# Performance work log

Hardware: AMD Instinct MI355X
Metric: run time of the kernel (lower is better)

The kernel has to match this reference:

```python
import jax, jax.numpy as jnp
from jax import lax
import numpy as np

D_MODEL = 1024
BATCH = 2
SEQ = 8192
DEPTH = 2

D_FF = 2816
N_HEADS = 16
N_KV_GROUPS = 2
HEADS_PER_GROUP = N_HEADS // N_KV_GROUPS
HEAD_DIM = 64
CMP_LEN = 32
CMP_STRIDE = 16
CMP_HIDDEN = 256
SEL_LEN = 64
N_SELECT = 16
WINDOW = 512
Q_BLOCK = 128
POOL_WINDOWS = (2, 4, 8, 16)
POOL_GROUP_DIM = 128
POOL_WIDTH = len(POOL_WINDOWS) * POOL_GROUP_DIM
N_BRANCHES = 2
Q_WIDTH = N_HEADS * HEAD_DIM
KV_WIDTH = N_KV_GROUPS * HEAD_DIM
N_NSA_GATES = 3 * N_HEADS
IN_SPLITS = (Q_WIDTH, KV_WIDTH, KV_WIDTH, KV_WIDTH, KV_WIDTH, KV_WIDTH, KV_WIDTH,
             N_NSA_GATES, POOL_WIDTH, N_BRANCHES * D_MODEL)
IN_WIDTH = sum(IN_SPLITS)
RMS_EPS = 1e-6
ALIBI_MAX_BIAS = 8.0


def rmsnorm(x, g):
    xf = x.astype(jnp.float32)
    y = xf * lax.rsqrt(jnp.mean(xf * xf, axis=-1, keepdims=True) + RMS_EPS)
    return (y * g.astype(jnp.float32)).astype(x.dtype)


def swiglu(x, w_gate, w_up, w_down):
    return (jax.nn.silu(x @ w_gate) * (x @ w_up)) @ w_down


def masked_softmax(s, mask):
    s = jnp.where(mask, s.astype(jnp.float32), -1e30)
    s = s - jnp.max(s, axis=-1, keepdims=True)
    p = jnp.where(mask, jnp.exp(s), 0.0)
    return p / jnp.maximum(jnp.sum(p, axis=-1, keepdims=True), 1e-30)


def alibi_slopes():
    h = jnp.arange(1, N_HEADS + 1, dtype=jnp.float32)
    m = jnp.exp2(-ALIBI_MAX_BIAS * h / N_HEADS)
    return m.reshape(N_KV_GROUPS, HEADS_PER_GROUP)


def multiscale_pool(u, w_group, scale):
    B, T, _ = u.shape
    n_g = len(POOL_WINDOWS)
    uf = u.astype(jnp.float32)
    cs = jnp.cumsum(uf, axis=1)
    pos = jnp.arange(T, dtype=jnp.float32)
    outs = []
    for gi, w in enumerate(POOL_WINDOWS):
        c = cs[..., gi * POOL_GROUP_DIM:(gi + 1) * POOL_GROUP_DIM]
        lag = jnp.pad(c, ((0, 0), (w, 0), (0, 0)))[:, :T]
        cnt = jnp.minimum(pos + 1.0, float(w))[None, :, None]
        outs.append((c - lag) / cnt)
    pooled = jnp.stack(outs, axis=2)
    delta = (pooled - uf.reshape(B, T, n_g, POOL_GROUP_DIM)).astype(u.dtype)
    mixed = jnp.einsum('btgc,gcd->btgd', delta, w_group).reshape(B, T, POOL_WIDTH)
    return mixed * scale


def compress_tokens(kv, pos_emb, w1, w2):
    B, T = kv.shape[:2]
    n_cmp = (T - CMP_LEN) // CMP_STRIDE + 1
    idx = jnp.arange(n_cmp)[:, None] * CMP_STRIDE + jnp.arange(CMP_LEN)[None, :]
    blocks = kv[:, idx] + pos_emb[None, None, :, None, :]
    blocks = blocks.transpose(0, 1, 3, 2, 4).reshape(B, n_cmp, N_KV_GROUPS, CMP_LEN * HEAD_DIM)
    return jax.nn.gelu(blocks @ w1) @ w2


def cmp_to_sel_overlap(T):
    n_cmp = (T - CMP_LEN) // CMP_STRIDE + 1
    n_sel = T // SEL_LEN
    cs = np.arange(n_cmp)[:, None] * CMP_STRIDE
    ss = np.arange(n_sel)[None, :] * SEL_LEN
    ov = np.clip(np.minimum(cs + CMP_LEN, ss + SEL_LEN) - np.maximum(cs, ss), 0, None) / CMP_LEN
    return jnp.asarray(ov, dtype=jnp.float32)


def nsa_attention(q, k_cmp, v_cmp, k_slc, v_slc, k_win, v_win, gates):
    B, T = q.shape[:2]
    n_cmp = k_cmp.shape[1]
    n_sel = T // SEL_LEN
    n_top = min(N_SELECT, n_sel)
    slopes = alibi_slopes()[None, :, :, None, None]
    overlap = cmp_to_sel_overlap(T)
    cmp_end = jnp.arange(n_cmp) * CMP_STRIDE + CMP_LEN - 1
    kb = k_slc.reshape(B, n_sel, SEL_LEN, N_KV_GROUPS, HEAD_DIM).transpose(0, 3, 1, 2, 4)
    vb = v_slc.reshape(B, n_sel, SEL_LEN, N_KV_GROUPS, HEAD_DIM).transpose(0, 3, 1, 2, 4)
    kw_pad = jnp.pad(k_win, ((0, 0), (WINDOW, 0), (0, 0), (0, 0)))
    vw_pad = jnp.pad(v_win, ((0, 0), (WINDOW, 0), (0, 0), (0, 0)))
    gather = jax.vmap(jax.vmap(lambda blk, ix: blk[ix]))
    sel_ids = jnp.arange(n_sel)
    n_sel_keys = n_top * SEL_LEN

    def query_block(c):
        q0 = c * Q_BLOCK
        t = q0 + jnp.arange(Q_BLOCK)
        qc = lax.dynamic_slice_in_dim(q, q0, Q_BLOCK, axis=1)
        gc = lax.dynamic_slice_in_dim(gates, q0, Q_BLOCK, axis=1)

        dist_c = (t[:, None] - cmp_end[None, :]).astype(jnp.float32)
        s = jnp.einsum('bqghd,bngd->bghqn', qc, k_cmp) - slopes * dist_c
        p_cmp = masked_softmax(s, dist_c >= 0)
        o_cmp = jnp.einsum('bghqn,bngd->bqghd', p_cmp.astype(v_cmp.dtype), v_cmp)

        score = jnp.einsum('bghqn,nj->bgqj', p_cmp, overlap)
        cur = t // SEL_LEN
        valid = sel_ids[None, :] * SEL_LEN <= t[:, None]
        forced = valid & ((sel_ids[None, :] == 0) | (sel_ids[None, :] == cur[:, None])
                          | (sel_ids[None, :] == cur[:, None] - 1))
        score = jnp.where(forced, jnp.inf, jnp.where(valid, score, -jnp.inf))
        _, idx = lax.top_k(score, n_top)
        ks = gather(kb, idx).reshape(B, N_KV_GROUPS, Q_BLOCK, n_sel_keys, HEAD_DIM)
        vs = gather(vb, idx).reshape(B, N_KV_GROUPS, Q_BLOCK, n_sel_keys, HEAD_DIM)
        kpos = (idx[..., None] * SEL_LEN + jnp.arange(SEL_LEN)).reshape(B, N_KV_GROUPS, Q_BLOCK, n_sel_keys)
        dist_s = (t[None, None, :, None] - kpos)[:, :, None]
        s = jnp.einsum('bqghd,bgqkd->bghqk', qc, ks) - slopes * dist_s.astype(jnp.float32)
        p = masked_softmax(s, dist_s >= 0)
        o_slc = jnp.einsum('bghqk,bgqkd->bqghd', p.astype(vs.dtype), vs)

        kw = lax.dynamic_slice_in_dim(kw_pad, q0, WINDOW + Q_BLOCK, axis=1)
        vw = lax.dynamic_slice_in_dim(vw_pad, q0, WINDOW + Q_BLOCK, axis=1)
        wpos = q0 - WINDOW + jnp.arange(WINDOW + Q_BLOCK)
        dist_w = t[:, None] - wpos[None, :]
        mask_w = (dist_w >= 0) & (dist_w < WINDOW) & (wpos[None, :] >= 0)
        s = jnp.einsum('bqghd,bkgd->bghqk', qc, kw) - slopes * dist_w.astype(jnp.float32)
        p = masked_softmax(s, mask_w)
        o_win = jnp.einsum('bghqk,bkgd->bqghd', p.astype(vw.dtype), vw)

        return gc[..., 0:1] * o_cmp + gc[..., 1:2] * o_slc + gc[..., 2:3] * o_win

    out = lax.map(query_block, jnp.arange(T // Q_BLOCK))
    return out.transpose(1, 0, 2, 3, 4, 5).reshape(B, T, N_HEADS * HEAD_DIM)


def setup_inputs(seed: int = 0) -> dict:
    key = jax.random.key(seed)
    ks = jax.random.split(key, 24)

    def dense(k, shape, fan_in):
        return jax.random.normal(k, shape, jnp.float32) * (fan_in ** -0.5)

    def gain(k, shape):
        return 1.0 + 0.01 * jax.random.normal(k, shape, jnp.float32)

    L = DEPTH
    return {
        "x": jax.random.normal(ks[0], (BATCH, SEQ, D_MODEL), jnp.float32),
        "ffn1_norm": gain(ks[1], (L, D_MODEL)),
        "ffn1_w_gate": dense(ks[2], (L, D_MODEL, D_FF), D_MODEL),
        "ffn1_w_up": dense(ks[3], (L, D_MODEL, D_FF), D_MODEL),
        "ffn1_w_down": dense(ks[4], (L, D_FF, D_MODEL), D_FF),
        "mix_norm": gain(ks[5], (L, D_MODEL)),
        "w_in": dense(ks[6], (L, D_MODEL, IN_WIDTH), D_MODEL),
        "cmp_pos": 0.1 * jax.random.normal(ks[7], (L, CMP_LEN, HEAD_DIM), jnp.float32),
        "cmp_k_w1": dense(ks[8], (L, CMP_LEN * HEAD_DIM, CMP_HIDDEN), CMP_LEN * HEAD_DIM),
        "cmp_k_w2": dense(ks[9], (L, CMP_HIDDEN, HEAD_DIM), CMP_HIDDEN),
        "cmp_v_w1": dense(ks[10], (L, CMP_LEN * HEAD_DIM, CMP_HIDDEN), CMP_LEN * HEAD_DIM),
        "cmp_v_w2": dense(ks[11], (L, CMP_HIDDEN, HEAD_DIM), CMP_HIDDEN),
        "pool_w": dense(ks[12], (L, len(POOL_WINDOWS), POOL_GROUP_DIM, POOL_GROUP_DIM), POOL_GROUP_DIM),
        "pool_scale": 1.0 + 0.1 * jax.random.normal(ks[13], (L, POOL_WIDTH), jnp.float32),
        "w_branch_pool": dense(ks[14], (L, POOL_WIDTH, D_MODEL), POOL_WIDTH),
        "w_branch_nsa": dense(ks[15], (L, Q_WIDTH, D_MODEL), Q_WIDTH),
        "w_out": dense(ks[16], (L, D_MODEL, D_MODEL), D_MODEL),
        "ffn2_norm": gain(ks[17], (L, D_MODEL)),
        "ffn2_w_gate": dense(ks[18], (L, D_MODEL, D_FF), D_MODEL),
        "ffn2_w_up": dense(ks[19], (L, D_MODEL, D_FF), D_MODEL),
        "ffn2_w_down": dense(ks[20], (L, D_FF, D_MODEL), D_FF),
        "final_norm": gain(ks[21], (D_MODEL,)),
    }


def reference(x, ffn1_norm, ffn1_w_gate, ffn1_w_up, ffn1_w_down, mix_norm, w_in, cmp_pos,
              cmp_k_w1, cmp_k_w2, cmp_v_w1, cmp_v_w2, pool_w, pool_scale, w_branch_pool,
              w_branch_nsa, w_out, ffn2_norm, ffn2_w_gate, ffn2_w_up, ffn2_w_down, final_norm):
    B, T, _ = x.shape
    split_points = list(np.cumsum(IN_SPLITS)[:-1])
    q_scale = HEAD_DIM ** -0.5
    for l in range(DEPTH):
        x = x + 0.5 * swiglu(rmsnorm(x, ffn1_norm[l]), ffn1_w_gate[l], ffn1_w_up[l], ffn1_w_down[l])

        h = rmsnorm(x, mix_norm[l])
        proj = h @ w_in[l]
        (q, kc, vc, ksl, vsl, kwn, vwn, g_nsa, u_pool, g_merge) = jnp.split(proj, split_points, axis=-1)
        kv_shape = (B, T, N_KV_GROUPS, HEAD_DIM)
        q = (q * q_scale).reshape(B, T, N_KV_GROUPS, HEADS_PER_GROUP, HEAD_DIM)
        k_cmp = compress_tokens(kc.reshape(kv_shape), cmp_pos[l], cmp_k_w1[l], cmp_k_w2[l])
        v_cmp = compress_tokens(vc.reshape(kv_shape), cmp_pos[l], cmp_v_w1[l], cmp_v_w2[l])
        nsa_gates = jax.nn.sigmoid(g_nsa).reshape(B, T, N_KV_GROUPS, HEADS_PER_GROUP, 3)
        o_nsa = nsa_attention(q, k_cmp, v_cmp, ksl.reshape(kv_shape), vsl.reshape(kv_shape),
                              kwn.reshape(kv_shape), vwn.reshape(kv_shape), nsa_gates)
        o_pool = multiscale_pool(u_pool, pool_w[l], pool_scale[l])

        g_pool, g_attn = jnp.split(jax.nn.sigmoid(g_merge), 2, axis=-1)
        merged = g_pool * (o_pool @ w_branch_pool[l]) + g_attn * (o_nsa @ w_branch_nsa[l])
        x = x + merged @ w_out[l]

        x = x + 0.5 * swiglu(rmsnorm(x, ffn2_norm[l]), ffn2_w_gate[l], ffn2_w_up[l], ffn2_w_down[l])
    return rmsnorm(x, final_norm)
```

## Files before the change

### kernel.hip

```cpp
#include <hip/hip_runtime.h>
#include <hip/hip_cooperative_groups.h>
#include <cstdio>
#include <cstdint>
namespace cg = cooperative_groups;
typedef float f32x4_z __attribute__((ext_vector_type(4)));
__device__ __forceinline__ f32x4_z zero4() { float z = 0.f; asm volatile("" : "+v"(z)); return (f32x4_z){z, z, z, z}; }
namespace pg8 {
#define PG8_LAS __attribute__((address_space(3)))
typedef unsigned short bf16_t;
typedef short bf16x8 __attribute__((ext_vector_type(8)));
typedef float f32x4 __attribute__((ext_vector_type(4)));
typedef unsigned u32x4 __attribute__((ext_vector_type(4)));
constexpr int BM = 256, BK = 64, HALF = 128, HTB = HALF * BK * 2  , STAGE_BYTES = 8 * HTB, NXCD = 8, WGM = 8;

__host__ __device__ __forceinline__ int lds_byte(int r, int c) { const int st = (r >> 4) * 2 + (c >> 5), rr = r & 15, cc = c & 31, ob = rr * 64 + cc * 2; return st * 1024 + (ob ^ (((ob >> 9) & 1) << 5)); }
__host__ __device__ __forceinline__ void stage_rc(int b, int& R, int& C) { const int st = b / 1024, sb = b % 1024, swz = sb ^ (((sb >> 9) & 1) << 5); R = (st >> 1) * 16 + swz / 64; C = (st & 1) * 32 + (swz % 64) / 2; }
__host__ __device__ __forceinline__ int perm32(int rho) { const int n = rho >> 4, i = rho & 15; return 8 * (i >> 2) + 4 * n + (i & 3); }

struct Unit { int pm, pn; long ka, kb; };
struct Gemm { const bf16_t* A; const bf16_t* Bt; int M, N, K, lda, ldb; };

struct StaticOrder {
    int nM, nN, nwg, G, c;
    __host__ __device__ void init(int M, int N, int G_, int c_) { nM = M / BM; nN = N / BM; nwg = nM * nN; G = G_; c = c_; }
    __host__ __device__ bool next(int i, Unit& u) const {
        const long L = (long)i * G + c; if (L >= nwg) return false;
        int wgid = (int)L; { const int q = nwg / NXCD, r = nwg % NXCD, xcd = wgid % NXCD, off = wgid / NXCD; wgid = (xcd < r ? xcd * (q + 1) : r * (q + 1) + (xcd - r) * q) + off; }
        const int nig = WGM * nN, gid = wgid / nig, fm = gid * WGM, gsz = (nM - fm) < WGM ? (nM - fm) : WGM;
        u.pm = fm + ((wgid % nig) % gsz); u.pn = (wgid % nig) / gsz; u.ka = 0; u.kb = 0; return true;
    }
    __device__ __forceinline__ void a_ready(const Unit&) const {}
    __device__ __forceinline__ void done(const Unit&) const {}
};
__device__ __forceinline__ unsigned cvt_pk_bf16(float lo, float hi) { unsigned r; asm volatile("v_cvt_pk_bf16_f32 %0, %1, %2" : "=v"(r) : "v"(lo), "v"(hi)); return r; }
template <class Epi, class Sched, bool ALIGN_EPI = false, bool SP2 = false>
__device__ __forceinline__ void gemm_phase(PG8_LAS unsigned char* lds, const Gemm g, const Sched& S, const Epi& E, int tid_in) {
    int tid_ = tid_in; asm volatile("" : "+v"(tid_));
    const int tid = tid_, wid = __builtin_amdgcn_readfirstlane(tid >> 6), lane = tid & 63, wr = wid >> 2, wc = wid & 3, fr = lane & 15, fq = lane >> 4;
    const int K = g.K, nt = K / BK;
    unsigned voffA[2], voffB[2];
#pragma unroll
    for (int i = 0; i < 2; ++i) { int R, C; stage_rc(tid * 16 + i * 8192, R, C); const int Rb = Epi::PERM ? ((R & ~31) + perm32(R & 31)) : R;
        voffA[i] = (unsigned)(R * g.lda + C) * 2u; voffB[i] = (unsigned)(Rb * g.ldb + C) * 2u; }
    const size_t kstep = (size_t)(BK * 2);
    const size_t hstepA = (size_t)HALF * g.lda * 2, hstepB = (size_t)HALF * g.ldb * 2;
    const size_t tstepA = 2 * hstepA, tstepB = 2 * hstepB;
    const unsigned ldsw = (unsigned)wid * 1024u;
    const int aoff = lds_byte(wr * 64 + fr, fq * 8), boff = lds_byte(wc * 32 + fr, fq * 8);
#define PG8_SA(b, h) (((b) * 2 + (h)) * HTB)
#define PG8_SB(b, h) ((4 + (b) * 2 + (h)) * HTB)
#define PG8_STAGE(bufoff, gbase, voff) do { _Pragma("unroll") for (int _i = 0; _i < 2; ++_i) { unsigned _v = (voff)[_i]; asm volatile("" : "+v"(_v)); \
        __builtin_amdgcn_global_load_lds((const unsigned*)((const char*)(gbase) + _v), (PG8_LAS unsigned*)(lds + (bufoff) + ldsw + _i * 8192), 16, 0, 0); } } while (0)
#define PG8_LDA(dst, b, h) do { _Pragma("unroll") for (int m = 0; m < 4; ++m) _Pragma("unroll") for (int k = 0; k < 2; ++k) dst[m][k] = *(const PG8_LAS bf16x8*)(lds + PG8_SA(b, h) + aoff + m * 2048 + k * 1024); } while (0)
#define PG8_LDB(dst, b, h) do { _Pragma("unroll") for (int n = 0; n < 2; ++n) _Pragma("unroll") for (int k = 0; k < 2; ++k) dst[n][k] = *(const PG8_LAS bf16x8*)(lds + PG8_SB(b, h) + boff + n * 2048 + k * 1024); } while (0)
#define PG8_MMA(ai, bj, At, Bt) do { __builtin_amdgcn_s_setprio(1); _Pragma("unroll") for (int m = 0; m < 4; ++m) _Pragma("unroll") for (int n = 0; n < 2; ++n) _Pragma("unroll") for (int k = 0; k < 2; ++k) \
        acc[ai][bj][m][n] = __builtin_amdgcn_mfma_f32_16x16x32_bf16(Bt[n][k], At[m][k], acc[ai][bj][m][n], 0, 0, 0); __builtin_amdgcn_s_setprio(0); } while (0)
#define PG8_WAIT_V(n) asm volatile("s_waitcnt vmcnt(" #n ")" ::: "memory")
#define PG8_WAIT_L(n) asm volatile("s_waitcnt lgkmcnt(" #n ")" ::: "memory")
#define PG8_BAR __builtin_amdgcn_s_barrier()
#define PG8_SCHED __builtin_amdgcn_sched_barrier(0)
    Unit cur, nxt; int ui = 0;
    if (!S.next(0, cur)) return;
    f32x4 acc[2][2][4][2];
#pragma unroll
    for (int a = 0; a < 2; ++a)
#pragma unroll
        for (int b = 0; b < 2; ++b)
#pragma unroll
            for (int m = 0; m < 4; ++m)
#pragma unroll
                for (int n = 0; n < 2; ++n) acc[a][b][m][n] = zero4();
    bf16x8 At[4][2], B0[2][2], B1[2][2];
    const char* cA = (const char*)g.A + (size_t)cur.pm * tstepA + cur.ka; const char* cB = (const char*)g.Bt + (size_t)cur.pn * tstepB + cur.kb;
    S.a_ready(cur);
    if constexpr (SP2) {
        PG8_STAGE(PG8_SB(0, 0), cB, voffB); PG8_STAGE(PG8_SB(0, 1), cB + hstepB, voffB); PG8_STAGE(PG8_SA(0, 0), cA, voffA); PG8_STAGE(PG8_SA(0, 1), cA + hstepA, voffA);
        if (wr == 1) PG8_BAR;
        PG8_WAIT_V(2); PG8_BAR;
        PG8_STAGE(PG8_SB(1, 0), cB + kstep, voffB); PG8_STAGE(PG8_SA(1, 0), cA + kstep, voffA); PG8_STAGE(PG8_SB(1, 1), cB + hstepB + kstep, voffB);
        PG8_WAIT_V(6); PG8_BAR;
    } else {
        PG8_STAGE(PG8_SB(0, 0), cB, voffB); PG8_STAGE(PG8_SA(0, 0), cA, voffA); PG8_STAGE(PG8_SB(0, 1), cB + hstepB, voffB); PG8_STAGE(PG8_SA(0, 1), cA + hstepA, voffA);
        if (wr == 1) PG8_BAR;
        PG8_WAIT_V(4); PG8_BAR;
        PG8_STAGE(PG8_SB(1, 0), cB + kstep, voffB); PG8_STAGE(PG8_SA(1, 0), cA + kstep, voffA); PG8_STAGE(PG8_SB(1, 1), cB + hstepB + kstep, voffB);
// ... 33 lines not shown
            PG8_LDA(At, 1, 1); PG8_STAGE(PG8_SA(1, 0), a3, voffA);
            PG8_BAR; PG8_WAIT_L(0); PG8_MMA(1, 0, At, B0); PG8_BAR; PG8_SCHED;
            PG8_STAGE(PG8_SB(1, 1), b3 + hstepB, voffB);
            PG8_WAIT_V(6); PG8_BAR; PG8_MMA(1, 1, At, B1); PG8_BAR;
            }
        }
        if constexpr (ALIGN_EPI) { if (wr == 0) PG8_BAR; }
        if constexpr (!Epi::AFTER_DRAIN) { E(acc, cur, wr, wc, fr, fq); S.done(cur); }
        if (!has_next) break;
#pragma unroll
        for (int a = 0; a < 2; ++a)
#pragma unroll
            for (int b = 0; b < 2; ++b)
#pragma unroll
                for (int m = 0; m < 4; ++m)
#pragma unroll
                    for (int n = 0; n < 2; ++n) acc[a][b][m][n] = zero4();
        cur = nxt; cA = nA; cB = nB; ++ui;
        if constexpr (ALIGN_EPI) { if (wr == 1) PG8_BAR; }
    }
    PG8_WAIT_V(0);
    if constexpr (!ALIGN_EPI) { if (wr == 0) PG8_BAR; }
    PG8_BAR;
    if constexpr (Epi::AFTER_DRAIN) { E.fused(acc, cur, wr, wc, fr, fq, lds, wid, lane); S.done(cur); }
#undef PG8_SA
#undef PG8_SB
#undef PG8_STAGE
#undef PG8_LDA
#undef PG8_LDB
#undef PG8_MMA
#undef PG8_WAIT_V
#undef PG8_WAIT_L
#undef PG8_BAR
#undef PG8_SCHED
}
}

typedef unsigned short bf16_t;
typedef short bf16x8 __attribute__((ext_vector_type(8)));
typedef float f32x4 __attribute__((ext_vector_type(4)));
typedef float f32x2 __attribute__((ext_vector_type(2)));
typedef unsigned u32x4 __attribute__((ext_vector_type(4)));
typedef unsigned u32x2 __attribute__((ext_vector_type(2)));
typedef _Float16 h16x8 __attribute__((ext_vector_type(8)));
#define LAS __attribute__((address_space(3)))

constexpr int NTOK = 16384, T = 8192, DM = 1024, DFF = 2816, NWAVES = 8, NTHREADS = 512;
constexpr int NWIN = 4608;
constexpr size_t MiB = 1u << 20;
constexpr size_t WS_WGU1 = 0, WS_WD1 = 11 * MiB, WS_WGU2 = 17 * MiB, WS_WD2 = 28 * MiB, WS_WIN = 34 * MiB, WS_WC1 = 43 * MiB,
                 WS_WBP = 45 * MiB, WS_WBN = 46 * MiB, WS_WO = 48 * MiB, WS_PW = 50 * MiB, WS_POSB = 51 * MiB,
                 WS_HN = 52 * MiB, WS_BIG = 84 * MiB, WS_Q = 84 * MiB, WS_GM = 116 * MiB, WS_KV = 180 * MiB, WS_GN = 204 * MiB,
                 WS_U = 207 * MiB, WS_OPOOL = 223 * MiB, WS_HID = 239 * MiB, WS_KCMP = 243 * MiB, WS_VCMPT = 243 * MiB + 256 * 1024;
constexpr size_t WS_BAR = 244 * MiB;
constexpr size_t KVT = (size_t)4 * 8192 * 64;
constexpr int LDS_BYTES = 143360;
constexpr int NPH_LAYER = 13, NPHASES = 2 * NPH_LAYER + 1;
constexpr float LOG2E = 1.4426950408889634f;
#ifndef ATT_NP
#define ATT_NP 2
#endif
#ifndef PROBE_MASK
#define PROBE_MASK 0
#endif
#ifndef SYNC_REPS
#define SYNC_REPS 1
#endif
#ifndef PHMASK
#define PHMASK 0x1fff
#endif

__device__ __forceinline__ int lane_id_volatile() { int l; asm volatile("v_mbcnt_lo_u32_b32 %0, -1, 0\n\tv_mbcnt_hi_u32_b32 %0, -1, %0" : "=v"(l)); return l; }
__device__ __forceinline__ unsigned f2bf(float f) { unsigned u = __builtin_bit_cast(unsigned, f); return (u + 0x7fffu + ((u >> 16) & 1u)) >> 16; }
__device__ __forceinline__ unsigned pk2(float lo, float hi) { return pg8::cvt_pk_bf16(lo, hi); }
__device__ __forceinline__ float bflo(unsigned w) { return __builtin_bit_cast(float, w << 16); }
__device__ __forceinline__ float bfhi(unsigned w) { return __builtin_bit_cast(float, w & 0xffff0000u); }
__device__ __forceinline__ float sigmoidf_(float x) { return 1.f / (1.f + __expf(-x)); }
__device__ __forceinline__ float sigmoid_fast(float x) { return __builtin_amdgcn_rcpf(1.f + __builtin_amdgcn_exp2f(x * -1.4426950408889634f)); }
__device__ __forceinline__ float shx(float v, int mask, int lane) { return __builtin_bit_cast(float, __builtin_amdgcn_ds_bpermute((lane ^ mask) << 2, __builtin_bit_cast(int, v))); }
__device__ __forceinline__ float wave_sum(float v, int lane) {
#pragma unroll
    for (int o = 1; o < 64; o <<= 1) v += shx(v, o, lane);
    return v;
}


struct EpiGU {
    static constexpr bool PERM = true, AFTER_DRAIN = false;
    bf16_t* O;
    __device__ __forceinline__ void operator()(const f32x4 (&acc)[2][2][4][2], const pg8::Unit& u, int wr, int wc, int, int) const {
        const int ln_ = lane_id_volatile(), fr = ln_ & 15, fq = ln_ >> 4;
        const int row0 = u.pm * 256 + wr * 64 + fr, col0 = u.pn * 128 + wc * 32 + 8 * fq;
#pragma unroll
        for (int ai = 0; ai < 2; ++ai)
#pragma unroll
            for (int m = 0; m < 4; ++m) {
                float r[8];
#pragma unroll
                for (int n = 0; n < 2; ++n)
#pragma unroll
                    for (int i = 0; i < 4; ++i) { const float g = acc[ai][0][m][n][i], up = acc[ai][1][m][n][i]; r[4 * n + i] = g * sigmoid_fast(g) * up; }
                u32x4 w; w.x = pk2(r[0], r[1]); w.y = pk2(r[2], r[3]); w.z = pk2(r[4], r[5]); w.w = pk2(r[6], r[7]);
                *(u32x4*)(O + (size_t)(row0 + ai * 128 + m * 16) * DFF + col0) = w;
            }
    }
};
// ... 125 lines not shown
    int G, c;
    __device__ bool next(int i, pg8::Unit& u) const {
        const int L = i * G + c; if (L >= 128) return false;
        u.pm = L >> 3; u.pn = u.pm >> 3; const int kc = L & 7; u.ka = (long)kc * 512; u.kb = (long)kc * 512; return true;
    }
    __device__ __forceinline__ void a_ready(const pg8::Unit&) const {}
    __device__ __forceinline__ void done(const pg8::Unit&) const {}
};

enum { MAP_PLAIN = 0, MAP_GU = 1, MAP_WIN = 2, MAP_C1 = 3 };
template <int MAP>
__device__ __forceinline__ void cvt_item(const float* s0, const float* s1, int ldsrc, int K, bf16_t* dst, int kb, int nb, float* scr, int lane) {
    const int k0 = 64 * kb, R0 = 32 * nb, n = lane & 31, R = R0 + n;
    const float* src = s0; int col = R;
    if (MAP == MAP_GU) { const int pn = R >> 8, bj = (R >> 7) & 1, j = R & 127; src = bj ? s1 : s0; col = 128 * pn + j; }
    if (MAP == MAP_WIN) { if (R < 1792) col = R; else if (R < 2304) col = 1840 + (R - 1792); else if (R < 4352) col = 2352 + (R - 2304); else if (R < 4400) col = 1792 + (R - 4352); else col = -1; }
    if (MAP == MAP_C1) { if (R >= 256) { src = s1; col = R - 256; } }
    float ld_[32];
    const float* sp_ = src + (size_t)(k0 + (lane >> 5)) * ldsrc + (col >= 0 ? col : 0);
#pragma unroll
    for (int i = 0; i < 32; ++i) ld_[i] = __builtin_nontemporal_load(sp_ + (size_t)(2 * i) * ldsrc);
#pragma unroll
    for (int i = 0; i < 32; ++i) { const int kk = 2 * i + (lane >> 5); scr[kk * 33 + n] = (col >= 0) ? ld_[i] : 0.f; }
    __builtin_amdgcn_fence(__ATOMIC_RELEASE, "wavefront"); __builtin_amdgcn_wave_barrier();
    const int c = lane & 7;
#pragma unroll
    for (int j = 0; j < 4; ++j) { const int nn = (lane >> 3) + 8 * j; const float* s = scr + (8 * c) * 33 + nn;
        u32x4 o; o.x = pk2(s[0 * 33], s[1 * 33]); o.y = pk2(s[2 * 33], s[3 * 33]); o.z = pk2(s[4 * 33], s[5 * 33]); o.w = pk2(s[6 * 33], s[7 * 33]);
        *(u32x4*)(dst + (size_t)(R0 + nn) * K + k0 + 8 * c) = o; }
    __builtin_amdgcn_fence(__ATOMIC_RELEASE, "wavefront"); __builtin_amdgcn_wave_barrier();
}

__device__ __forceinline__ void rms_row_bf16(const float* xrow, const float* gain, bf16_t* orow, int lane) {
    const f32x4* xr = (const f32x4*)xrow + lane; const f32x4* gr = (const f32x4*)gain + lane;
    f32x4 v[4]; float s = 0.f;
#pragma unroll
    for (int j = 0; j < 4; ++j) { v[j] = xr[64 * j]; s += (v[j].x * v[j].x + v[j].y * v[j].y) + (v[j].z * v[j].z + v[j].w * v[j].w); }
    const float r = 1.f / sqrtf(wave_sum(s, lane) * (1.f / DM) + 1e-6f);
    u32x2* o8 = (u32x2*)orow + lane;
#pragma unroll
    for (int j = 0; j < 4; ++j) { const f32x4 g = gr[64 * j]; u32x2 w; w.x = pk2(v[j].x * r * g.x, v[j].y * r * g.y); w.y = pk2(v[j].z * r * g.z, v[j].w * r * g.w); o8[64 * j] = w; }
}
__device__ __forceinline__ void rms_row_f32(const float* xrow, const float* gain, float* orow, int lane) {
    const f32x4* xr = (const f32x4*)xrow + lane; const f32x4* gr = (const f32x4*)gain + lane;
    f32x4 v[4]; float s = 0.f;
#pragma unroll
    for (int j = 0; j < 4; ++j) { v[j] = xr[64 * j]; s += (v[j].x * v[j].x + v[j].y * v[j].y) + (v[j].z * v[j].z + v[j].w * v[j].w); }
    const float r = 1.f / sqrtf(wave_sum(s, lane) * (1.f / DM) + 1e-6f);
    f32x4* o = (f32x4*)orow + lane;
#pragma unroll
    for (int j = 0; j < 4; ++j) { const f32x4 g = gr[64 * j]; o[64 * j] = v[j] * r * g; }
}

template <bool F32OUT>
__device__ __forceinline__ void rms_rows4(const float* x, const float* gain, void* out, int m0, int mstride, int lane) {
    f32x4 v[4][4]; float s[4];
#pragma unroll
    for (int r = 0; r < 4; ++r) { const int mr_ = m0 + r * mstride; const f32x4* xr = (const f32x4*)(x + (size_t)(mr_ < NTOK ? mr_ : m0) * DM) + lane;
#pragma unroll
        for (int j = 0; j < 4; ++j) v[r][j] = xr[64 * j]; }
#pragma unroll
    for (int r = 0; r < 4; ++r) { s[r] = 0.f;
#pragma unroll
        for (int j = 0; j < 4; ++j) s[r] += (v[r][j].x * v[r][j].x + v[r][j].y * v[r][j].y) + (v[r][j].z * v[r][j].z + v[r][j].w * v[r][j].w); }
#pragma unroll
    for (int o = 1; o < 64; o <<= 1)
#pragma unroll
        for (int r = 0; r < 4; ++r) s[r] += shx(s[r], o, lane);
    const f32x4* gr = (const f32x4*)gain + lane;
    f32x4 g[4];
#pragma unroll
    for (int j = 0; j < 4; ++j) g[j] = gr[64 * j];
#pragma unroll
    for (int r = 0; r < 4; ++r) { const int mr_ = m0 + r * mstride; if (mr_ < NTOK) { const float rr = 1.f / sqrtf(s[r] * (1.f / DM) + 1e-6f);
        if (F32OUT) { f32x4* o = (f32x4*)((float*)out + (size_t)mr_ * DM) + lane;
#pragma unroll
            for (int j = 0; j < 4; ++j) o[64 * j] = v[r][j] * rr * g[j]; }
        else { u32x2* o8 = (u32x2*)((bf16_t*)out + (size_t)mr_ * DM) + lane;
#pragma unroll
            for (int j = 0; j < 4; ++j) { u32x2 w; w.x = pk2(v[r][j].x * rr * g[j].x, v[r][j].y * rr * g[j].y); w.y = pk2(v[r][j].z * rr * g[j].z, v[r][j].w * rr * g[j].w); o8[64 * j] = w; } } } }
}

__device__ __forceinline__ bf16x8 ld8(const bf16_t* p) { return *(const bf16x8*)p; }
template <int CTRL> __device__ __forceinline__ float dpp_f(float v) { return __builtin_bit_cast(float, __builtin_amdgcn_update_dpp(0, __builtin_bit_cast(int, v), CTRL, 0xf, 0xf, false)); }
__device__ __forceinline__ int late_head(int g) { return g * 8 + (lane_id_volatile() & 7); }
constexpr int QS = 272;

typedef unsigned v4u32_t __attribute__((ext_vector_type(4)));
struct KvSrc { __amdgpu_buffer_rsrc_t rs; const char* base; unsigned koff, voff; };
template <bool LOADV>
__device__ __forceinline__ void kv_load(const KvSrc& S, const bf16_t* __restrict__ K, const bf16_t* __restrict__ Vt, bf16x8 (&kf)[8], bf16x8 (&vf)[8]) {
    const unsigned sk = (unsigned)((const char*)K - S.base), sv = (unsigned)((const char*)Vt - S.base);
#pragma unroll
    for (int c = 0; c < 2; ++c)
#pragma unroll
        for (int a = 0; a < 2; ++a)
#pragma unroll
            for (int kk = 0; kk < 2; ++kk)
                kf[(c * 2 + a) * 2 + kk] = __builtin_bit_cast(bf16x8, __builtin_amdgcn_raw_buffer_load_b128(S.rs, S.koff + (unsigned)(c * 2048 + a * 256), sk + (unsigned)(kk * 4096), 0));
    if (LOADV) {
#pragma unroll
        for (int dd = 0; dd < 4; ++dd)
#pragma unroll
            for (int c = 0; c < 2; ++c)
                vf[dd * 2 + c] = __builtin_bit_cast(bf16x8, __builtin_amdgcn_raw_buffer_load_b128(S.rs, S.voff + (unsigned)(dd * 1024), sv + (unsigned)(c * 4096), 0));
    }
}

template <int MODE, int KSTEP>
__device__ __forceinline__ void grp_compute(const bf16x8 (&kf)[8], const bf16x8 (&vf)[8], const bf16x8 (&qf)[2], float sl2, int dl, unsigned wlimit, bool lanesel, bool need_mask,
                                            float& m, float& l, f32x4 (&o)[4], float mfix, float* scq, int jbase, int lane) {
    const int mr = lane & 15, kq = lane >> 4;
    const float bl = -sl2 * (float)dl, slk = sl2 * (float)KSTEP;
    f32x4 s[2][2];
#pragma unroll
    for (int c = 0; c < 2; ++c)
#pragma unroll
        for (int a = 0; a < 2; ++a) {
            f32x4 z;
#pragma unroll
            for (int i = 0; i < 4; ++i) z[i] = __builtin_fmaf((float)(32 * c + 4 * a + i), slk, bl);
            z = __builtin_amdgcn_mfma_f32_16x16x32_bf16(kf[(c * 2 + a) * 2 + 0], qf[0], z, 0, 0, 0);
            s[c][a] = __builtin_amdgcn_mfma_f32_16x16x32_bf16(kf[(c * 2 + a) * 2 + 1], qf[1], z, 0, 0, 0);
        }
    if (need_mask) {
#pragma unroll
        for (int c = 0; c < 2; ++c)
#pragma unroll
            for (int a = 0; a < 2; ++a)
#pragma unroll
                for (int i = 0; i < 4; ++i) { const unsigned d = (unsigned)(dl - (32 * c + 4 * a + i) * KSTEP); const bool v = lanesel && (d < wlimit); s[c][a][i] = v ? s[c][a][i] : -1e30f; }
    }
    float bm = -1e30f;
// ... 291 lines not shown
    constexpr int NIT = 2 * I_GU + 2 * I_D + I_WIN + I_C1 + I_BP + I_BN + I_WO + I_PW;
    for (int it = wv; it < NIT; it += nw) {
        int r = it;
        if (r < I_GU) { if ((mask >> 0) & 1u) cvt_item<MAP_GU>(wg1, wu1, DFF, DM, (bf16_t*)(ws + WS_WGU1), r / 176, r % 176, scr, lane); continue; } r -= I_GU;
        if (r < I_GU) { if ((mask >> 1) & 1u) cvt_item<MAP_GU>(wg2, wu2, DFF, DM, (bf16_t*)(ws + WS_WGU2), r / 176, r % 176, scr, lane); continue; } r -= I_GU;
        if (r < I_D) { if ((mask >> 2) & 1u) cvt_item<MAP_PLAIN>(wd1, wd1, DM, DFF, (bf16_t*)(ws + WS_WD1), r / 32, r % 32, scr, lane); continue; } r -= I_D;
        if (r < I_D) { if ((mask >> 3) & 1u) cvt_item<MAP_PLAIN>(wd2, wd2, DM, DFF, (bf16_t*)(ws + WS_WD2), r / 32, r % 32, scr, lane); continue; } r -= I_D;
        if (r < I_WIN) { if ((mask >> 4) & 1u) cvt_item<MAP_WIN>(win, win, 4400, DM, (bf16_t*)(ws + WS_WIN), r / 144, r % 144, scr, lane); continue; } r -= I_WIN;
        if (r < I_C1) { if ((mask >> 5) & 1u) cvt_item<MAP_C1>(w1k, w1v, 256, 2048, (bf16_t*)(ws + WS_WC1), r / 16, r % 16, scr, lane); continue; } r -= I_C1;
        if (r < I_BP) { if ((mask >> 6) & 1u) cvt_item<MAP_PLAIN>(wbp, wbp, DM, 512, (bf16_t*)(ws + WS_WBP), r / 32, r % 32, scr, lane); continue; } r -= I_BP;
        if (r < I_BN) { if ((mask >> 7) & 1u) cvt_item<MAP_PLAIN>(wbn, wbn, DM, DM, (bf16_t*)(ws + WS_WBN), r / 32, r % 32, scr, lane); continue; } r -= I_BN;
        if (r < I_WO) { if ((mask >> 8) & 1u) cvt_item<MAP_PLAIN>(wo, wo, DM, DM, (bf16_t*)(ws + WS_WO), r / 32, r % 32, scr, lane); continue; } r -= I_WO;
        { const int gi = r >> 3, rr = r & 7; if ((mask >> 9) & 1u) cvt_item<MAP_PLAIN>(pw + gi * 16384, pw, 128, 128, (bf16_t*)(ws + WS_PW) + gi * 16384, rr >> 2, rr & 3, scr, lane); }
    }
}

__device__ __forceinline__ void run_phase(ArgsP ap, int ph, unsigned char* lds, int rep, int wave_s) {
    const auto& args = *ap;
    int bid_ = blockIdx.x; asm volatile("" : "+s"(bid_));
    const int wave = wave_s;
    const int G = gridDim.x, bid = bid_, gw = bid * NWAVES + wave, NGW = G * NWAVES;
#define PHASE_IDS const int tid = wave_s * 64 + lane_id_volatile(); const int lane = tid & 63; (void)tid; (void)lane
    unsigned char* ws = args.ws;
    PG8_LAS unsigned char* ldsl = (PG8_LAS unsigned char*)lds;
    bf16_t* HN = (bf16_t*)(ws + WS_HN); bf16_t* HFF = (bf16_t*)(ws + WS_BIG); bf16_t* Q = (bf16_t*)(ws + WS_Q); _Float16* GM = (_Float16*)(ws + WS_GM);
    bf16_t* KV = (bf16_t*)(ws + WS_KV); float* GN = (float*)(ws + WS_GN); bf16_t* U = (bf16_t*)(ws + WS_U); bf16_t* OPOOL = (bf16_t*)(ws + WS_OPOOL);
    float* HID = (float*)(ws + WS_HID); bf16_t* KCMP = (bf16_t*)(ws + WS_KCMP); bf16_t* VCMPT = (bf16_t*)(ws + WS_VCMPT); float* POSB = (float*)(ws + WS_POSB);
    bf16_t* ONSA = HN; bf16_t* MG = Q;
    float* X = args.out;
    if (ph == 2 * NPH_LAYER) {
        PHASE_IDS;
        for (int mrow = gw; mrow < NTOK; mrow += 4 * NGW) rms_rows4<true>(X, args.in[21], X, mrow, NGW, lane);
        return;
    }
    const int l = ph / NPH_LAYER, p = ph % NPH_LAYER;
    if (!((PHMASK >> p) & 1)) return;
    switch (p) {
    case 0: {
        PHASE_IDS;
        float* scr = (float*)lds + wave * (64 * 33);
        const float* w1k = args.in[8] + (size_t)l * 2048 * 256; const float* w1v = args.in[10] + (size_t)l * 2048 * 256;
        constexpr unsigned CV_A = 1u << 0, CV_B = (1u << 2) | (1u << 4) | (1u << 5) | (1u << 9), CV_C = (1u << 1) | (1u << 3) | (1u << 6) | (1u << 7) | (1u << 8);
        convert_weights(ap, l, ws, scr, lane, gw, NGW, (G == 256) ? CV_A : (CV_A | CV_B | CV_C));
        const float* xin = (l == 0) ? args.in[0] : X;
        const float* gain = args.in[1] + l * DM;
        for (int mrow = gw; mrow < NTOK; mrow += 4 * NGW) rms_rows4<false>(xin, gain, HN, mrow, NGW, lane);
        const float* pos = args.in[7] + l * 2048;
        for (int it = gw; it < 512; it += NGW) { const int kvs = it >> 8, j = it & 255; const float* w1 = kvs ? w1v : w1k; float s = 0.f;
            for (int i = 0; i < 32; ++i) { const int k = lane + 64 * i; s += pos[k] * w1[(size_t)k * 256 + j]; }
            s = wave_sum(s, lane); if (lane == 0) POSB[it] = s; }
        break; }
    case 1: case 11: {
        PHASE_IDS;
        pg8::Gemm g{HN, (const bf16_t*)(ws + (p == 1 ? WS_WGU1 : WS_WGU2)), NTOK, 2 * DFF, DM, DM, DM}; pg8::StaticOrder S; S.init(NTOK, 2 * DFF, G, bid);
        EpiGU E{HFF};
        pg8::gemm_phase<EpiGU, pg8::StaticOrder, true, true>(ldsl, g, S, E, tid);
        if (p == 1 && G == 256 && bid >= 128) {
            const int lane2 = lane_id_volatile();
            convert_weights(ap, l, ws, (float*)lds + wave * (64 * 33), lane2, (bid - 128) * NWAVES + wave, 128 * NWAVES, (1u << 2) | (1u << 4) | (1u << 5) | (1u << 9));
        }
        break; }
    case 2: case 12: {
        PHASE_IDS;
        pg8::Gemm g{HFF, (const bf16_t*)(ws + (p == 2 ? WS_WD1 : WS_WD2)), NTOK, DM, DFF, DFF, DFF}; pg8::StaticOrder S; S.init(NTOK, DM, G, bid);
        EpiResid E{(l == 0 && p == 2 && rep == 0) ? args.in[0] : X, X, rep ? 0.f : 0.5f};
        pg8::gemm_phase<EpiResid, pg8::StaticOrder, true, true>(ldsl, g, S, E, tid);
        break; }
    case 3: case 10: {
        PHASE_IDS;
        const float* gain = (p == 3 ? args.in[5] : args.in[17]) + l * DM;
        for (int mrow = gw; mrow < NTOK; mrow += 4 * NGW) rms_rows4<false>(X, gain, HN, mrow, NGW, lane);
        break; }
    case 4: {
        PHASE_IDS;
        pg8::Gemm g{HN, (const bf16_t*)(ws + WS_WIN), NTOK, NWIN, DM, DM, DM}; pg8::StaticOrder S; S.init(NTOK, NWIN, G, bid);
        EpiWin E{Q, KV, GN, U, GM};
        pg8::gemm_phase<EpiWin, pg8::StaticOrder, true, true>(ldsl, g, S, E, tid);
        if (G == 256 && bid >= 128) {
            const int lane2 = lane_id_volatile();
            convert_weights(ap, l, ws, (float*)lds + wave * (64 * 33), lane2, (bid - 128) * NWAVES + wave, 128 * NWAVES, (1u << 1) | (1u << 3) | (1u << 6) | (1u << 7) | (1u << 8));
        }
        break; }
    case 5: {
        PHASE_IDS;
        { pg8::Gemm g{KV, (const bf16_t*)(ws + WS_WC1), 4096, 512, 256, 1024, 2048}; CmpOrder S{G, bid}; EpiSplitK E{(float*)HN};
          pg8::gemm_phase<EpiSplitK, CmpOrder, true, true>(ldsl, g, S, E, tid); }
        const bf16_t* PWT = (const bf16_t*)(ws + WS_PW); const float* pscale = args.in[13] + l * 512;
        const int lane2 = lane_id_volatile();
        const int mr = lane2 & 15, kq = lane2 >> 4;
        const int gi = gw & 3, wq = gw >> 2, nwq = NGW >> 2;
        bf16x8 bw[8][4];
#pragma unroll
        for (int nn = 0; nn < 8; ++nn)
#pragma unroll
            for (int kk = 0; kk < 4; ++kk) bw[nn][kk] = ld8(PWT + (size_t)gi * 16384 + (16 * nn + mr) * 128 + kk * 32 + kq * 8);
        f32x4 scv[8];
#pragma unroll
        for (int nn = 0; nn < 8; ++nn) scv[nn] = *(const f32x4*)(pscale + gi * 128 + 16 * nn + 4 * kq);
        const bool deal_ = (G == 256);
        const int tt_first = deal_ ? (bid < 128 ? wq : wq) : wq, tt_step = deal_ ? 256 : nwq, tt_end = deal_ ? (bid < 128 ? 256 : 1024) : 1024;
        for (int tt = tt_first; tt < tt_end; tt += tt_step) {
            const int row = tt * 16 + mr, t = row & 8191;
            bf16x8 af[4];
            pool_delta(U, row, t, gi, kq, mr, af);
#pragma unroll
            for (int nn = 0; nn < 8; ++nn) {
                f32x4 acc = zero4();
#pragma unroll
                for (int kk = 0; kk < 4; ++kk) acc = __builtin_amdgcn_mfma_f32_16x16x32_bf16(bw[nn][kk], af[kk], acc, 0, 0, 0);
                const int c0 = gi * 128 + 16 * nn + 4 * kq;
                u32x2 o; o.x = pk2(acc[0] * scv[nn][0], acc[1] * scv[nn][1]); o.y = pk2(acc[2] * scv[nn][2], acc[3] * scv[nn][3]);
                *(u32x2*)(OPOOL + (size_t)row * 512 + c0) = o;
            }
        }
        break; }
    case 6: {
        PHASE_IDS;
        float* w2s = (float*)lds; float* hs = (float*)lds + 16384 + wave * 256;
        for (int rb = bid; rb < 256; rb += G) {
            const int kvs = rb >> 7; const float* w2 = (kvs ? args.in[11] : args.in[9]) + (size_t)l * 256 * 64;
            __syncthreads();
            for (int i = tid; i < 16384 / 4; i += NTHREADS) ((f32x4*)w2s)[i] = ((const f32x4*)w2)[i];
            __syncthreads();
            for (int rr = 0; rr < 2; ++rr) {
                const int rowi = rb * 16 + wave * 2 + rr, r2 = rowi & 2047, bg = r2 >> 9, n = r2 & 511;
                float outv = 0.f;
                if (n < 511) {
#pragma unroll
                    for (int i = 0; i < 4; ++i) { const int j = lane + 64 * i; float x = POSB[kvs * 256 + j]; { const float* pp = (const float*)HN + (size_t)rowi * 256 + j;
#pragma unroll
                        for (int kc = 0; kc < 8; ++kc) x += pp[(size_t)kc * (4096 * 256)]; }
                        const float y = 0.7978845608028654f * (x + 0.044715f * x * x * x); const float th = 1.f - 2.f / (1.f + __expf(2.f * y)); hs[j] = 0.5f * x * (1.f + th); }
                    __builtin_amdgcn_fence(__ATOMIC_RELEASE, "wavefront"); __builtin_amdgcn_wave_barrier();
                    for (int j = 0; j < 256; ++j) outv += hs[j] * w2s[j * 64 + lane];
                    __builtin_amdgcn_fence(__ATOMIC_RELEASE, "wavefront"); __builtin_amdgcn_wave_barrier();
                }
                if (kvs == 0) KCMP[((size_t)(bg * 8 + (n >> 6)) * 2 + (lane >> 5)) * 2048 + (n & 63) * 32 + (lane & 31)] = (bf16_t)f2bf(outv);
                else VCMPT[((size_t)(bg * 8 + (n >> 6)) * 2 + ((n & 63) >> 5)) * 2048 + lane * 32 + (n & 31)] = (bf16_t)f2bf(outv);
            }
        }
        break; }
    case 7: {
        PHASE_IDS;
        constexpr int NP = ATT_NP, NQ = 2 * NP;
        float* wl = (float*)lds + wave * (NQ * QS + NP * 4 * 64 * 4 + NP * 2 * 64 * 4);
        if ((G & 7) == 0) {
            const int xcd = bid & 7, bg = xcd >> 1, hx = xcd & 1, lw = (bid >> 3) * NWAVES + wave, nlw = (G >> 3) * NWAVES;
            for (int i = lw; i < T / NQ / 2; i += nlw) attn_item<NP>(bg, (2 * i + hx) * NQ, Q, KV, KCMP, VCMPT, GN, ONSA, wl, lane);
        } else {
            for (int qi = gw; qi < 4 * T / NQ; qi += NGW) attn_item<NP>((qi * NQ) >> 13, (qi * NQ) & 8191, Q, KV, KCMP, VCMPT, GN, ONSA, wl, lane);
        }
        break; }
    case 8: {
        PHASE_IDS;
        { pg8::Gemm g{OPOOL, (const bf16_t*)(ws + WS_WBP), NTOK, DM, 512, 512, 512}; pg8::StaticOrder S; S.init(NTOK, DM, G, bid); EpiMerge<0> E{MG, GM};
          pg8::gemm_phase<EpiMerge<0>, pg8::StaticOrder, true, true>(ldsl, g, S, E, tid); }
        __syncthreads();
        { pg8::Gemm g{ONSA, (const bf16_t*)(ws + WS_WBN), NTOK, DM, DM, DM, DM}; pg8::StaticOrder S; S.init(NTOK, DM, G, bid); EpiMerge<1> E{MG, GM};
          pg8::gemm_phase<EpiMerge<1>, pg8::StaticOrder, true, true>(ldsl, g, S, E, tid); }
        break; }
    case 9: {
        PHASE_IDS;
        pg8::Gemm g{MG, (const bf16_t*)(ws + WS_WO), NTOK, DM, DM, DM, DM}; pg8::StaticOrder S; S.init(NTOK, DM, G, bid);
        EpiResid E{X, X, rep ? 0.f : 1.0f};
        pg8::gemm_phase<EpiResid, pg8::StaticOrder, true, true>(ldsl, g, S, E, tid);
        break; }
    default: break;
    }
}

__global__ void __launch_bounds__(NTHREADS, 2) fwd_kernel(Args args) {
    extern __shared__ __attribute__((aligned(16))) unsigned char lds[];
    cg::grid_group grid = cg::this_grid();
    const int ph_lo = args.ph_lo, ph_hi = args.ph_hi;
    volatile LAS unsigned* bst = (volatile LAS unsigned*)((LAS unsigned char*)lds + (LDS_BYTES - 64));
    const int wave_s = __builtin_amdgcn_readfirstlane((int)threadIdx.x >> 6);
    if (threadIdx.x == 0) { bst[0] = 0u; bst[1] = 0u; }
    __syncthreads();
    (void)xcd_barrier_post((unsigned*)(args.ws + WS_BAR), bst);
    if (ph_hi < 0) grid.sync();
    for (int ph = ph_lo; ph < ph_hi; ++ph) {
        ArgsP ap = (ArgsP)__builtin_amdgcn_kernarg_segment_ptr(); asm volatile("" : "+s"(ap));
        { const int pp = ph % NPH_LAYER; const int reps = (((PROBE_MASK >> pp) & 1) && ph < 2 * NPH_LAYER) ? 2 : 1; for (int r = 0; r < reps; ++r) { if (r) __syncthreads(); run_phase(ap, ph, lds, r, wave_s); } }
        if (ph + 1 < ph_hi) for (int sr = 0; sr < SYNC_REPS; ++sr) {
            XcdBarrier xb2; xb2.bar = (unsigned*)(ap->ws + WS_BAR); xb2.x = xb_xcc_id(); xb2.st = (volatile LAS unsigned*)((LAS unsigned char*)lds + (LDS_BYTES - 64));
            xcd_barrier(xb2, wave_s * 64 + lane_id_volatile()); }
    }
}

#ifndef N_LAUNCH_MODE
#define N_LAUNCH_MODE 0
#endif

extern "C" void kernel_launch(void* const* d_in, const int* in_sizes, int n_in, void* d_out, int out_size, void* d_ws, size_t ws_size, hipStream_t stream) {
    static int grid = 0;
    if (grid == 0) {
        int dev = 0, cus = 0, per_cu = 0;
        (void)hipGetDevice(&dev);
        (void)hipDeviceGetAttribute(&cus, hipDeviceAttributeMultiprocessorCount, dev);
        (void)hipFuncSetAttribute((const void*)fwd_kernel, hipFuncAttributeMaxDynamicSharedMemorySize, LDS_BYTES);
        (void)hipOccupancyMaxActiveBlocksPerMultiprocessor(&per_cu, (const void*)fwd_kernel, NTHREADS, LDS_BYTES);
        if (per_cu < 1) per_cu = 1;
        grid = cus * per_cu;
        if (grid > 256) grid = 256;
        (void)hipGetLastError();
    }
    (void)hipMemsetAsync((char*)d_ws + WS_BAR, 0, XCD_BAR_WORDS * 4, stream);
    Args a{};
    for (int i = 0; i < 22; ++i) a.in[i] = (const float*)d_in[i];
    a.out = (float*)d_out; a.ws = (unsigned char*)d_ws;
#if N_LAUNCH_MODE == 0
    a.ph_lo = 0; a.ph_hi = NPHASES;
    void* kargs[] = {&a};
    hipError_t e = hipLaunchCooperativeKernel((const void*)fwd_kernel, dim3(grid), dim3(NTHREADS), kargs, LDS_BYTES, stream);
    if (e != hipSuccess) fprintf(stderr, "cooperative launch failed: %s (grid %d)\n", hipGetErrorString(e), grid);
#else
    for (int ph = 0; ph < NPHASES; ++ph) {
        a.ph_lo = ph; a.ph_hi = ph + 1;
        hipLaunchKernelGGL(fwd_kernel, dim3(grid), dim3(NTHREADS), LDS_BYTES, stream, a);
    }
#endif
}
```

Baseline: 2.593 ms.

## Fuse RMSNorm into following GEMM phases with per-row-block counters instead of grid barriers

When the grid has 256 blocks, the standalone RMSNorm phases before the input projection and the second FFN are skipped, along with their grid-wide barriers. Each block now normalizes its own 64 rows at the start of the GEMM phase, writes them with agent-scope atomic stores, and increments a counter per 256-row block. GEMM tiles then spin-wait on that counter before loading A, so work can start without a full grid sync. The cost is spin-wait latency, extra atomics, and a larger memset to clear the counters, and correctness depends on the grid being exactly 256 blocks.

```diff
diff --git a/kernel.hip b/kernel.hip
--- a/kernel.hip
+++ b/kernel.hip
@@ -31,6 +31,20 @@
     }
     __device__ __forceinline__ void a_ready(const Unit&) const {}
     __device__ __forceinline__ void done(const Unit&) const {}
+};
+struct CountedOrder : StaticOrder {
+    const unsigned* ready; unsigned need; int wave;
+    __device__ __forceinline__ void a_ready(const Unit& u) const {
+        if (need == 0u) return;
+        if (wave == 0) {
+            unsigned spins = 0u;
+            while ((unsigned)__builtin_amdgcn_readfirstlane((int)__hip_atomic_load(ready + 64 * u.pm, __ATOMIC_RELAXED, __HIP_MEMORY_SCOPE_AGENT)) < need) {
+                __builtin_amdgcn_s_sleep(2); if (++spins > (1u << 22)) break; }
+            __builtin_amdgcn_fence(__ATOMIC_ACQUIRE, "agent");
+            asm volatile("s_waitcnt vmcnt(0)" ::: "memory");
+        }
+        asm volatile("" ::: "memory"); __builtin_amdgcn_s_barrier(); asm volatile("" ::: "memory");
+    }
 };
 __device__ __forceinline__ unsigned cvt_pk_bf16(float lo, float hi) { unsigned r; asm volatile("v_cvt_pk_bf16_f32 %0, %1, %2" : "=v"(r) : "v"(lo), "v"(hi)); return r; }
 template <class Epi, class Sched, bool ALIGN_EPI = false, bool SP2 = false>
@@ -170,6 +184,7 @@
                  WS_WBP = 45 * MiB, WS_WBN = 46 * MiB, WS_WO = 48 * MiB, WS_PW = 50 * MiB, WS_POSB = 51 * MiB,
                  WS_HN = 52 * MiB, WS_BIG = 84 * MiB, WS_Q = 84 * MiB, WS_GM = 116 * MiB, WS_KV = 180 * MiB, WS_GN = 204 * MiB,
                  WS_U = 207 * MiB, WS_OPOOL = 223 * MiB, WS_HID = 239 * MiB, WS_KCMP = 243 * MiB, WS_VCMPT = 243 * MiB + 256 * 1024;
+constexpr size_t WS_CNT = 244 * MiB + 16384;
 constexpr size_t WS_BAR = 244 * MiB;
 constexpr size_t KVT = (size_t)4 * 8192 * 64;
 constexpr int LDS_BYTES = 143360;
@@ -401,7 +416,7 @@
     for (int j = 0; j < 4; ++j) { const f32x4 g = gr[64 * j]; o[64 * j] = v[j] * r * g; }
 }
 
-template <bool F32OUT>
+template <bool F32OUT, bool WT = false>
 __device__ __forceinline__ void rms_rows4(const float* x, const float* gain, void* out, int m0, int mstride, int lane) {
     f32x4 v[4][4]; float s[4];
 #pragma unroll
@@ -427,7 +442,8 @@
             for (int j = 0; j < 4; ++j) o[64 * j] = v[r][j] * rr * g[j]; }
         else { u32x2* o8 = (u32x2*)((bf16_t*)out + (size_t)mr_ * DM) + lane;
 #pragma unroll
-            for (int j = 0; j < 4; ++j) { u32x2 w; w.x = pk2(v[r][j].x * rr * g[j].x, v[r][j].y * rr * g[j].y); w.y = pk2(v[r][j].z * rr * g[j].z, v[r][j].w * rr * g[j].w); o8[64 * j] = w; } } } }
+            for (int j = 0; j < 4; ++j) { u32x2 w; w.x = pk2(v[r][j].x * rr * g[j].x, v[r][j].y * rr * g[j].y); w.y = pk2(v[r][j].z * rr * g[j].z, v[r][j].w * rr * g[j].w); if (WT) __hip_atomic_store((unsigned long long*)(o8 + 64 * j), (unsigned long long)w.x | ((unsigned long long)w.y << 32), __ATOMIC_RELAXED, __HIP_MEMORY_SCOPE_AGENT);
+                else o8[64 * j] = w; } } } }
 }
 
 __device__ __forceinline__ bf16x8 ld8(const bf16_t* p) { return *(const bf16x8*)p; }
@@ -825,9 +841,17 @@
         break; }
     case 1: case 11: {
         PHASE_IDS;
-        pg8::Gemm g{HN, (const bf16_t*)(ws + (p == 1 ? WS_WGU1 : WS_WGU2)), NTOK, 2 * DFF, DM, DM, DM}; pg8::StaticOrder S; S.init(NTOK, 2 * DFF, G, bid);
+        const bool fuse_ = (p == 11 && G == 256);
+        unsigned* cnt_ = (unsigned*)(ws + WS_CNT) + (size_t)(l * 2 + 1) * 64 * 64;
+        if (fuse_) {
+            const float* gain = args.in[17] + l * DM; const int m0 = bid * 64 + wave * 8;
+            rms_rows4<false, true>(X, gain, HN, m0, 1, lane); rms_rows4<false, true>(X, gain, HN, m0 + 4, 1, lane);
+            asm volatile("s_waitcnt vmcnt(0)" ::: "memory"); __syncthreads();
+            if (tid == 0) { (void)__hip_atomic_fetch_add(cnt_ + (bid >> 2) * 64, 1u, __ATOMIC_RELAXED, __HIP_MEMORY_SCOPE_AGENT); }
+        }
+        pg8::Gemm g{HN, (const bf16_t*)(ws + (p == 1 ? WS_WGU1 : WS_WGU2)), NTOK, 2 * DFF, DM, DM, DM}; pg8::CountedOrder S; S.init(NTOK, 2 * DFF, G, bid); S.ready = cnt_; S.need = fuse_ ? 4u : 0u; S.wave = wave;
         EpiGU E{HFF};
-        pg8::gemm_phase<EpiGU, pg8::StaticOrder, true, true>(ldsl, g, S, E, tid);
+        pg8::gemm_phase<EpiGU, pg8::CountedOrder, true, true>(ldsl, g, S, E, tid);
         if (p == 1 && G == 256 && bid >= 128) {
             const int lane2 = lane_id_volatile();
             convert_weights(ap, l, ws, (float*)lds + wave * (64 * 33), lane2, (bid - 128) * NWAVES + wave, 128 * NWAVES, (1u << 2) | (1u << 4) | (1u << 5) | (1u << 9));
@@ -846,9 +870,17 @@
         break; }
     case 4: {
         PHASE_IDS;
-        pg8::Gemm g{HN, (const bf16_t*)(ws + WS_WIN), NTOK, NWIN, DM, DM, DM}; pg8::StaticOrder S; S.init(NTOK, NWIN, G, bid);
+        const bool fuse_ = (G == 256);
+        unsigned* cnt_ = (unsigned*)(ws + WS_CNT) + (size_t)(l * 2 + 0) * 64 * 64;
+        if (fuse_) {
+            const float* gain = args.in[5] + l * DM; const int m0 = bid * 64 + wave * 8;
+            rms_rows4<false, true>(X, gain, HN, m0, 1, lane); rms_rows4<false, true>(X, gain, HN, m0 + 4, 1, lane);
+            asm volatile("s_waitcnt vmcnt(0)" ::: "memory"); __syncthreads();
+            if (tid == 0) { (void)__hip_atomic_fetch_add(cnt_ + (bid >> 2) * 64, 1u, __ATOMIC_RELAXED, __HIP_MEMORY_SCOPE_AGENT); }
+        }
+        pg8::Gemm g{HN, (const bf16_t*)(ws + WS_WIN), NTOK, NWIN, DM, DM, DM}; pg8::CountedOrder S; S.init(NTOK, NWIN, G, bid); S.ready = cnt_; S.need = fuse_ ? 4u : 0u; S.wave = wave;
         EpiWin E{Q, KV, GN, U, GM};
-        pg8::gemm_phase<EpiWin, pg8::StaticOrder, true, true>(ldsl, g, S, E, tid);
+        pg8::gemm_phase<EpiWin, pg8::CountedOrder, true, true>(ldsl, g, S, E, tid);
         if (G == 256 && bid >= 128) {
             const int lane2 = lane_id_volatile();
             convert_weights(ap, l, ws, (float*)lds + wave * (64 * 33), lane2, (bid - 128) * NWAVES + wave, 128 * NWAVES, (1u << 1) | (1u << 3) | (1u << 6) | (1u << 7) | (1u << 8));
@@ -953,6 +985,7 @@
     (void)xcd_barrier_post((unsigned*)(args.ws + WS_BAR), bst);
     if (ph_hi < 0) grid.sync();
     for (int ph = ph_lo; ph < ph_hi; ++ph) {
+        if (gridDim.x == 256 && (ph % NPH_LAYER == 3 || ph % NPH_LAYER == 10) && ph < 2 * NPH_LAYER) continue;
         ArgsP ap = (ArgsP)__builtin_amdgcn_kernarg_segment_ptr(); asm volatile("" : "+s"(ap));
         { const int pp = ph % NPH_LAYER; const int reps = (((PROBE_MASK >> pp) & 1) && ph < 2 * NPH_LAYER) ? 2 : 1; for (int r = 0; r < reps; ++r) { if (r) __syncthreads(); run_phase(ap, ph, lds, r, wave_s); } }
         if (ph + 1 < ph_hi) for (int sr = 0; sr < SYNC_REPS; ++sr) {
@@ -978,7 +1011,7 @@
         if (grid > 256) grid = 256;
         (void)hipGetLastError();
     }
-    (void)hipMemsetAsync((char*)d_ws + WS_BAR, 0, XCD_BAR_WORDS * 4, stream);
+    (void)hipMemsetAsync((char*)d_ws + WS_BAR, 0, 16384 + 4 * 64 * 256, stream);
     Args a{};
     for (int i = 0; i < 22; ++i) a.in[i] = (const float*)d_in[i];
     a.out = (float*)d_out; a.ws = (unsigned char*)d_ws;
```

Measured after the change: 2.590 ms (median of 3 runs). No clear change (-0.1%).
